# Performance work log

Measured on AMD Instinct MI355X. Metric: run time of the kernel, lower is better.

The kernel has to match this reference:

```python
"""Two layers of a hybrid causal decoder trunk with Hymba-style parallel head groups.

Each layer (x: (BATCH, SEQ, D_MODEL), conditioning c: (BATCH, D_MODEL)):
  1. macaron half-step SwiGLU FFN   x += 1/2 * gate1 * FFN1(adaLN1(RMSNorm(x)))
  2. parallel token mixing          x += gate2 * W_out [A | B | C](adaLN2(RMSNorm(x)) W_in)
       A: stick-breaking attention (4 heads x 64), no positional encoding, strictly causal
       B: LongNet dilated sliding-window attention (4 heads x 64), patterns (128,1),(512,4),(2048,16),
          QK-norm + rotary, patterns merged by their softmax denominators
       C: HGRN2 gated linear recurrence (4 heads, state 128 x 128), per-layer forget lower bound
  3. macaron half-step SwiGLU FFN   x += 1/2 * gate3 * FFN2(adaLN3(RMSNorm(x)))
adaLN: (shift, scale, gate) for the three sub-layers = SiLU(c) W_mod + b_mod.
Output: (BATCH, SEQ, D_MODEL).
"""
import jax, jax.numpy as jnp
from jax import lax

D_MODEL = 1024
BATCH = 2
SEQ = 16384
DEPTH = 2

HEAD_DIM = 64
SB_HEADS = 4
DIL_HEADS = 4
HGRN_HEADS = 4
HGRN_DK = 128
HGRN_DV = 128
SB_WIDTH = SB_HEADS * HEAD_DIM
DIL_WIDTH = DIL_HEADS * HEAD_DIM
HGRN_WIDTH = HGRN_HEADS * HGRN_DV
HGRN_KDIM = HGRN_HEADS * HGRN_DK
MIX_WIDTH = SB_WIDTH + DIL_WIDTH + HGRN_WIDTH
IN_SPLITS = (SB_WIDTH, SB_WIDTH, SB_WIDTH, DIL_WIDTH, DIL_WIDTH, DIL_WIDTH, HGRN_KDIM, HGRN_KDIM, HGRN_WIDTH, HGRN_WIDTH)
IN_WIDTH = 3 * SB_WIDTH + 3 * DIL_WIDTH + 2 * HGRN_KDIM + 2 * HGRN_WIDTH
D_FF = 2816
QBLK = 128
HGRN_CHUNK = 64
DIL_PATTERNS = ((128, 1), (512, 4), (2048, 16))
ROPE_THETA = 10000.0
EPS = 1e-6
LB_FLOOR = 1e-30
NEG_BIG = -1e30
N_MOD = 9
HALF_STEP = 0.5


def _rmsnorm(x):
    xf = x.astype(jnp.float32)
    return (xf * lax.rsqrt(jnp.mean(xf * xf, axis=-1, keepdims=True) + EPS)).astype(x.dtype)


def _split_heads(x, n_heads):
    b, s, w = x.shape
    return x.reshape(b, s, n_heads, w // n_heads).transpose(0, 2, 1, 3)


def _merge_heads(x):
    b, h, s, d = x.shape
    return x.transpose(0, 2, 1, 3).reshape(b, s, h * d)


def _rope(x):
    s, d = x.shape[2], x.shape[3]
    half = d // 2
    inv_freq = ROPE_THETA ** (-jnp.arange(half, dtype=jnp.float32) * 2.0 / d)
    ang = jnp.arange(s, dtype=jnp.float32)[:, None] * inv_freq[None, :]
    cos, sin = jnp.cos(ang), jnp.sin(ang)
    xf = x.astype(jnp.float32)
    x1, x2 = xf[..., :half], xf[..., half:]
    return jnp.concatenate([x1 * cos - x2 * sin, x2 * cos + x1 * sin], axis=-1).astype(x.dtype)


def _swiglu(h, w_gate, w_up, w_down):
    return (jax.nn.silu(h @ w_gate) * (h @ w_up)) @ w_down


def _stick_breaking(q, k, v):
    b, h, s, d = q.shape
    nb = s // QBLK
    qf = q.astype(jnp.float32) * (d ** -0.5)
    kf = k.astype(jnp.float32)
    vf = v.astype(jnp.float32)
    q_blocks = qf.reshape(b, h, nb, QBLK, d).transpose(2, 0, 1, 3, 4)
    starts = jnp.arange(nb, dtype=jnp.int32) * QBLK
    kpos = jnp.arange(s, dtype=jnp.int32)

    def block(args):
        qb, start = args
        z = jnp.einsum('bhqd,bhkd->bhqk', qb, kf)
        qpos = start + jnp.arange(QBLK, dtype=jnp.int32)
        causal = kpos[None, :] < qpos[:, None]
        log_not_beta = jnp.where(causal, jax.nn.log_sigmoid(-z), 0.0)
        tail = lax.cumsum(log_not_beta, axis=3, reverse=True) - log_not_beta
        log_w = jnp.where(causal, jax.nn.log_sigmoid(z) + tail, NEG_BIG)
        w = jnp.exp(log_w)
        return jnp.einsum('bhqk,bhkd->bhqd', w, vf)

    out = lax.map(block, (q_blocks, starts))
    return out.transpose(1, 2, 0, 3, 4).reshape(b, h, s, d)


def _dilated_partial(q, k, v, window, dilation):
    b, h, s, d = q.shape
    steps = window // dilation
    sub_len = -(-s // (QBLK * dilation)) * QBLK
    pad = sub_len * dilation - s
    nb = sub_len // QBLK

    def to_residue(x):
        x = jnp.pad(x.astype(jnp.float32), ((0, 0), (0, 0), (0, pad), (0, 0)))
        x = x.reshape(b, h, sub_len, dilation, d).transpose(0, 1, 3, 2, 4)
        return x.reshape(b, h, dilation, nb, QBLK, d)

    qr, kr, vr = to_residue(q), to_residue(k), to_residue(v)

    def with_prev_block(x):
        prev = jnp.pad(x, ((0, 0), (0, 0), (0, 0), (1, 0), (0, 0), (0, 0)))[:, :, :, :-1]
        return jnp.concatenate([prev, x], axis=4)

    kw, vw = with_prev_block(kr), with_prev_block(vr)
    scores = jnp.einsum('bhrnqd,bhrnkd->bhrnqk', qr, kw)
    a_idx = jnp.arange(QBLK)[:, None]
    k_idx = jnp.arange(2 * QBLK)[None, :]
    dist = a_idx + QBLK - k_idx
    band = (dist >= 0) & (dist <= steps)
    valid = band[None] & ((jnp.arange(nb)[:, None, None] > 0) | (k_idx[None] >= QBLK))
    scores = jnp.where(valid, scores, NEG_BIG)
    mx = jnp.max(scores, axis=-1)
    p = jnp.where(valid, jnp.exp(scores - mx[..., None]), 0.0)
    den = jnp.sum(p, axis=-1)
    num = jnp.einsum('bhrnqk,bhrnkd->bhrnqd', p, vw)

    def back(x):
        x = x.reshape((b, h, dilation, sub_len) + x.shape[5:])
        perm = (0, 1, 3, 2) + tuple(range(4, x.ndim))
        x = x.transpose(perm).reshape((b, h, sub_len * dilation) + x.shape[4:])
        return x[:, :, :s]

    return back(num), back(den), back(mx)


def _dilated_mixture(q, k, v):
    parts = [_dilated_partial(q, k, v, w, r) for (w, r) in DIL_PATTERNS]
    m_all = parts[0][2]
    for _, _, m in parts[1:]:
        m_all = jnp.maximum(m_all, m)
    num = 0.0
    den = 0.0
    for n_i, d_i, m_i in parts:
        scale = jnp.exp(m_i - m_all)
        num = num + n_i * scale[..., None]
        den = den + d_i * scale
    return num / den[..., None]


def _hgrn2_chunkwise(q, k, v, log_f):
    b, h, s, dk = q.shape
    dv = v.shape[-1]
    n = s // HGRN_CHUNK

    def chunks(x):
        return x.astype(jnp.float32).reshape(b, h, n, HGRN_CHUNK, x.shape[-1]).transpose(2, 0, 1, 3, 4)

    qc, kc, vc = chunks(q), chunks(k), chunks(v)
    g_cum = jnp.cumsum(chunks(log_f), axis=3)
    causal = jnp.tril(jnp.ones((HGRN_CHUNK, HGRN_CHUNK), dtype=bool))[:, :, None]

    def step(state, xs):
        qb, kb, vb, gb = xs
        diff = gb[:, :, :, None, :] - gb[:, :, None, :, :]
        decay = jnp.where(causal, jnp.exp(jnp.where(causal, diff, 0.0)), 0.0)
        scores = jnp.einsum('bhtd,bhsd,bhtsd->bhts', qb, kb, decay)
        o = jnp.einsum('bhts,bhsv->bhtv', scores, vb) + jnp.einsum('bhtd,bhdv->bhtv', qb * jnp.exp(gb), state)
        g_last = gb[:, :, -1, :]
        new_state = jnp.exp(g_last)[..., None] * state + jnp.einsum('bhsd,bhsv->bhdv', kb * jnp.exp(g_last[:, :, None, :] - gb), vb)
        return new_state, o

    state0 = jnp.zeros((b, h, dk, dv), jnp.float32)
    _, o = lax.scan(step, state0, (qc, kc, vc, g_cum))
    return o.transpose(1, 2, 0, 3, 4).reshape(b, h, s, dv)


def _hybrid_mixer(h, w_in, w_out, q_norm_g, k_norm_g, hgrn_norm_g, lower_bound):
    dt = h.dtype
    proj = h @ w_in
    offsets = []
    acc = 0
    for wdt in IN_SPLITS[:-1]:
        acc += wdt
        offsets.append(acc)
    qa, ka, va, qd, kd, vd, qh, fh, ih, gh = jnp.split(proj, offsets, axis=-1)

    o_a = _stick_breaking(_split_heads(qa, SB_HEADS), _split_heads(ka, SB_HEADS), _split_heads(va, SB_HEADS))

    qd = _rope(_rmsnorm(_split_heads(qd, DIL_HEADS)) * q_norm_g) * (HEAD_DIM ** -0.5)
    kd = _rope(_rmsnorm(_split_heads(kd, DIL_HEADS)) * k_norm_g)
    o_d = _dilated_mixture(qd, kd, _split_heads(vd, DIL_HEADS))

    lb = lower_bound.reshape(HGRN_HEADS, 1, HGRN_DK).astype(jnp.float32)
    z = _split_heads(fh, HGRN_HEADS).astype(jnp.float32)
    log_f = jnp.logaddexp(jnp.log(jnp.maximum(lb, LB_FLOOR)), jnp.log1p(-lb) + jax.nn.log_sigmoid(z))
    k_h = -jnp.expm1(log_f)
    q_h = jax.nn.silu(_split_heads(qh, HGRN_HEADS))
    o_h = _hgrn2_chunkwise(q_h, k_h, _split_heads(ih, HGRN_HEADS), log_f)
    o_h = _rmsnorm(o_h) * hgrn_norm_g * jax.nn.silu(_split_heads(gh, HGRN_HEADS).astype(jnp.float32))

    y = jnp.concatenate([_merge_heads(o_a).astype(dt), _merge_heads(o_d).astype(dt), _merge_heads(o_h).astype(dt)], axis=-1)
    return y @ w_out


def setup_inputs(seed: int = 0) -> dict:
    key = jax.random.key(seed)
    ks = jax.random.split(key, 16)

    def nrm(k, shape, scale):
        return jax.random.normal(k, shape, jnp.float32) * scale

    return {
        "x": nrm(ks[0], (BATCH, SEQ, D_MODEL), 1.0),
        "c": nrm(ks[1], (BATCH, D_MODEL), 1.0),
        "w_mod": nrm(ks[2], (DEPTH, D_MODEL, N_MOD * D_MODEL), D_MODEL ** -0.5),
        "b_mod": nrm(ks[3], (DEPTH, N_MOD * D_MODEL), 0.02),
        "ffn1_w_gate": nrm(ks[4], (DEPTH, D_MODEL, D_FF), D_MODEL ** -0.5),
        "ffn1_w_up": nrm(ks[5], (DEPTH, D_MODEL, D_FF), D_MODEL ** -0.5),
        "ffn1_w_down": nrm(ks[6], (DEPTH, D_FF, D_MODEL), D_FF ** -0.5),
        "w_in": nrm(ks[7], (DEPTH, D_MODEL, IN_WIDTH), D_MODEL ** -0.5),
        "w_out": nrm(ks[8], (DEPTH, MIX_WIDTH, D_MODEL), MIX_WIDTH ** -0.5),
        "q_norm_g": 1.0 + nrm(ks[9], (DEPTH, HEAD_DIM), 0.02),
        "k_norm_g": 1.0 + nrm(ks[10], (DEPTH, HEAD_DIM), 0.02),
        "hgrn_norm_g": 1.0 + nrm(ks[11], (DEPTH, HGRN_DV), 0.02),
        "hgrn_lb_logits": nrm(ks[12], (DEPTH, HGRN_KDIM), 0.5),
        "ffn2_w_gate": nrm(ks[13], (DEPTH, D_MODEL, D_FF), D_MODEL ** -0.5),
        "ffn2_w_up": nrm(ks[14], (DEPTH, D_MODEL, D_FF), D_MODEL ** -0.5),
        "ffn2_w_down": nrm(ks[15], (DEPTH, D_FF, D_MODEL), D_FF ** -0.5),
    }


def reference(x, c, w_mod, b_mod, ffn1_w_gate, ffn1_w_up, ffn1_w_down, w_in, w_out, q_norm_g, k_norm_g, hgrn_norm_g, hgrn_lb_logits, ffn2_w_gate, ffn2_w_up, ffn2_w_down):
    lb_sm = jax.nn.softmax(hgrn_lb_logits.astype(jnp.float32), axis=0)
    lower_bounds = jnp.clip(jnp.cumsum(lb_sm, axis=0) - lb_sm[0:1], 0.0, 1.0 - EPS)
    for l in range(DEPTH):
        mod = jax.nn.silu(c) @ w_mod[l] + b_mod[l]
        sh1, sc1, g1, sh2, sc2, g2, sh3, sc3, g3 = jnp.split(mod[:, None, :], N_MOD, axis=-1)
        h = _rmsnorm(x) * (1.0 + sc1) + sh1
        x = x + HALF_STEP * g1 * _swiglu(h, ffn1_w_gate[l], ffn1_w_up[l], ffn1_w_down[l])
        h = _rmsnorm(x) * (1.0 + sc2) + sh2
        x = x + g2 * _hybrid_mixer(h, w_in[l], w_out[l], q_norm_g[l], k_norm_g[l], hgrn_norm_g[l], lower_bounds[l])
        h = _rmsnorm(x) * (1.0 + sc3) + sh3
        x = x + HALF_STEP * g3 * _swiglu(h, ffn2_w_gate[l], ffn2_w_up[l], ffn2_w_down[l])
    return x
```

## Files before the change

kernel.hip:

```cpp
#include <hip/hip_runtime.h>
#include <hip/hip_cooperative_groups.h>
#include <cstdio>
#include <cstdint>
namespace cg = cooperative_groups;

typedef unsigned short bf16_t;
typedef short bf16x8 __attribute__((ext_vector_type(8)));
typedef _Float16 f16x8 __attribute__((ext_vector_type(8)));
typedef float f32x2 __attribute__((ext_vector_type(2)));
typedef float f32x4 __attribute__((ext_vector_type(4)));
typedef float f32x16 __attribute__((ext_vector_type(16)));
typedef unsigned u32x2 __attribute__((ext_vector_type(2)));
typedef unsigned u32x4 __attribute__((ext_vector_type(4)));
typedef __bf16 bf16x2_t __attribute__((ext_vector_type(2)));

#define DI __device__ __forceinline__
#define LAS __attribute__((address_space(3)))

constexpr int D_MODEL = 1024, BATCH = 2, SEQ = 16384, DEPTH = 2, D_FF = 2816;
constexpr int M_TOK = BATCH * SEQ;
constexpr int PW = 3584;
constexpr int C_QA = 0, C_KA = 256, C_VA = 512, C_QD = 768, C_KD = 1024, C_VD = 1280, C_QH = 1536, C_FH = 2048, C_IH = 2560, C_GH = 3072;
constexpr int NMOD = 9 * D_MODEL;
constexpr float EPS = 1e-6f;
// ... 318 lines not shown
    for (;;) {
        sum = 0u; cnt = 0u; mine = 0u;
#pragma unroll
        for (unsigned j = 0; j < 16; ++j) { const unsigned c = xb_ld(&bar[XB_XCNT(j)]); sum += c; cnt += (c > 0u) ? 1u : 0u; mine = (j == x) ? c : mine; }
        if (sum == G) break;
        __builtin_amdgcn_s_sleep(1);
        if ((++sp & 255u) == 0u) { if (xb_ld(&bar[XB_TMO])) break; if (sp > XB_SPIN_CAP) { atomicAdd(&bar[XB_TMO], 1u); break; } }
    }
    nloc = mine > 0u ? mine : 1u; nx = cnt > 0u ? cnt : 1u;
}
DI void xcd_barrier(const XcdBarrier& b) {
    asm volatile("s_waitcnt vmcnt(0)" ::: "memory");
    __syncthreads();
    if (threadIdx.x == 0) {
        unsigned* bar = b.bar;
        __builtin_amdgcn_s_waitcnt(0);
        unsigned nloc = b.st[0], nx = b.st[1];
        if (nloc == 0u) { xcd_barrier_complete(bar, b.x, nloc, nx); b.st[0] = nloc; b.st[1] = nx; }
        const unsigned old = xb_add(&bar[XB_XSUB(b.x)], 1u);
        const unsigned gen = old / nloc;
        if (old + 1u == (gen + 1u) * nloc) {
            __builtin_amdgcn_fence(__ATOMIC_RELEASE, "agent");
            asm volatile("s_waitcnt vmcnt(0)" ::: "memory");
            const unsigned og = xb_add(&bar[XB_TOP], 1u);
            const unsigned tg = og / nx;
            if (og + 1u == (tg + 1u) * nx) xb_add(&bar[XB_TOPGEN], 1u);
            else XB_SPIN(xb_ld(&bar[XB_TOPGEN]) == tg, bar);
            __builtin_amdgcn_fence(__ATOMIC_ACQUIRE, "agent");
            xb_add(&bar[XB_XGEN(b.x)], 1u);
            asm volatile("s_waitcnt vmcnt(0)" ::: "memory");
        } else {
            XB_SPIN(xb_ld(&bar[XB_XGEN(b.x)]) == gen, bar);
            __builtin_amdgcn_fence(__ATOMIC_ACQUIRE, "agent");
            asm volatile("s_waitcnt vmcnt(0)" ::: "memory");
        }
    }
    __syncthreads();
}

DI void transpose_item(const float* W, int K, int N, bf16_t* WT, int mode, float* scr, int item, int lane) {
    const int nblk = N / 32, kb = item / nblk, nb = item % nblk, k0 = 64 * kb, n0 = 32 * nb;
    const int drow0 = (mode == 0) ? n0 : ((n0 >> 7) * 256 + (n0 & 127) + (mode == 2 ? 128 : 0));
#pragma unroll 8
    for (int i = 0; i < 32; ++i) { const int kk = 2 * i + (lane >> 5); scr[kk * 33 + (lane & 31)] = W[(size_t)(k0 + kk) * N + n0 + (lane & 31)]; }
    LDS_WAIT(); asm volatile("" ::: "memory");
    const int cch = lane & 7;
#pragma unroll
    for (int j = 0; j < 4; ++j) { const int n = (lane >> 3) + 8 * j; const float* s = scr + (8 * cch) * 33 + n;
        u32x4 o; o.x = pk2(s[0 * 33], s[1 * 33]); o.y = pk2(s[2 * 33], s[3 * 33]); o.z = pk2(s[4 * 33], s[5 * 33]); o.w = pk2(s[6 * 33], s[7 * 33]);
        *(u32x4*)(WT + (size_t)(drow0 + n) * K + k0 + 8 * cch) = o; }
    LDS_WAIT(); asm volatile("" ::: "memory");
}

template <class PT> DI void phase_prep(const PT& p, unsigned char* lds, int gw, int NGW, int wave, int lane) {
    float* scr = (float*)(lds + wave * 16384);
    constexpr int I_G = (D_MODEL / 64) * (D_FF / 32);
    constexpr int I_D = (D_FF / 64) * (D_MODEL / 32);
    constexpr int I_IN = (D_MODEL / 64) * (PW / 32);
    constexpr int I_OUT = (D_MODEL / 64) * (D_MODEL / 32);
    constexpr int I_LAYER = 4 * I_G + 2 * I_D + I_IN + I_OUT;
    constexpr int I_MOD = DEPTH * (NMOD / 64);
    constexpr int NITEMS = I_MOD + 1 + DEPTH * I_LAYER;
    for (int it = gw; it < NITEMS; it += NGW) {
        if (it < I_MOD) {
            const int l = it / (NMOD / 64), n = (it % (NMOD / 64)) * 64 + lane;
            for (int k = lane; k < 2 * D_MODEL; k += 64) scr[k] = silu_f(p.c[k]);
            LDS_WAIT(); asm volatile("" ::: "memory");
            const float* W = p.w_mod + (size_t)l * D_MODEL * NMOD + n;
            float a0 = 0.f, a1 = 0.f;
#pragma unroll 8
            for (int k = 0; k < D_MODEL; ++k) { const float w = W[(size_t)k * NMOD]; a0 += scr[k] * w; a1 += scr[D_MODEL + k] * w; }
            const float bm = p.b_mod[l * NMOD + n];
            float* mod = (float*)(p.ws + WS_MOD);
            mod[(l * 2 + 0) * NMOD + n] = a0 + bm; mod[(l * 2 + 1) * NMOD + n] = a1 + bm;
            LDS_WAIT(); asm volatile("" ::: "memory");
            continue;
        }
        if (it == I_MOD) {
            float* lb = (float*)(p.ws + WS_LB);
            for (int i = lane; i < 512; i += 64) { const float l0 = p.lbl[i], l1 = p.lbl[512 + i]; const float mx = fmaxf(l0, l1);
                const float e0 = __expf(l0 - mx), e1 = __expf(l1 - mx); const float s0 = e0 / (e0 + e1), s1 = e1 / (e0 + e1);
                lb[i] = fminf(fmaxf(s0 - s0, 0.f), 1.0f - EPS); lb[512 + i] = fminf(fmaxf((s0 + s1) - s0, 0.f), 1.0f - EPS); }
            continue;
        }
        int r = it - I_MOD - 1; const int l = r / I_LAYER; r -= l * I_LAYER;
        bf16_t* wl = (bf16_t*)(p.ws + WS_WEIGHTS + (size_t)l * WL_SIZE);
        const size_t o_gu = (size_t)l * D_MODEL * D_FF, o_in = (size_t)l * D_MODEL * PW, o_out = (size_t)l * D_MODEL * D_MODEL;
        if (r < I_G) { transpose_item(p.f1g + o_gu, D_MODEL, D_FF, wl + WL_GU1 / 2, 1, scr, r, lane); continue; } r -= I_G;
        if (r < I_G) { transpose_item(p.f1u + o_gu, D_MODEL, D_FF, wl + WL_GU1 / 2, 2, scr, r, lane); continue; } r -= I_G;
        if (r < I_D) { transpose_item(p.f1d + o_gu, D_FF, D_MODEL, wl + WL_DN1 / 2, 0, scr, r, lane); continue; } r -= I_D;
        if (r < I_IN) { transpose_item(p.w_in + o_in, D_MODEL, PW, wl + WL_IN / 2, 0, scr, r, lane); continue; } r -= I_IN;
        if (r < I_OUT) { transpose_item(p.w_out + o_out, D_MODEL, D_MODEL, wl + WL_OUT / 2, 0, scr, r, lane); continue; } r -= I_OUT;
        if (r < I_G) { transpose_item(p.f2g + o_gu, D_MODEL, D_FF, wl + WL_GU2 / 2, 1, scr, r, lane); continue; } r -= I_G;
        if (r < I_G) { transpose_item(p.f2u + o_gu, D_MODEL, D_FF, wl + WL_GU2 / 2, 2, scr, r, lane); continue; } r -= I_G;
        transpose_item(p.f2d + o_gu, D_FF, D_MODEL, wl + WL_DN2 / 2, 0, scr, r, lane);
    }
}


template <class PT> DI void phase_prep2(const PT& p, unsigned char* ws, int gw, int NGW, int lane) {
    const float* mod = (const float*)(ws + WS_MOD);
    float* SHW = (float*)(ws + WS_SHW);
    for (int it = gw; it < DEPTH * SHW_N; it += NGW) {
        const int l = it / SHW_N, j = it % SHW_N;
        const bf16_t* wl = (const bf16_t*)(ws + WS_WEIGHTS + (size_t)l * WL_SIZE); const bf16_t* row; int shsel;
        if (j < 2 * D_FF) { row = wl + WL_GU1 / 2 + (size_t)j * D_MODEL; shsel = 0; }
        else if (j < 2 * D_FF + PW) { row = wl + WL_IN / 2 + (size_t)(j - 2 * D_FF) * D_MODEL; shsel = 3; }
        else { row = wl + WL_GU2 / 2 + (size_t)(j - 2 * D_FF - PW) * D_MODEL; shsel = 6; }
        const float* sh0 = mod + (size_t)(l * 2) * NMOD + shsel * D_MODEL; const float* sh1 = sh0 + NMOD;
        float a0 = 0.f, a1 = 0.f;
#pragma unroll
        for (int h = 0; h < 2; ++h) { const int k0 = h * 512 + 8 * lane; const u32x4 w = *(const u32x4*)(row + k0);
            const float wv[8] = {bflo(w.x), bfhi(w.x), bflo(w.y), bfhi(w.y), bflo(w.z), bfhi(w.z), bflo(w.w), bfhi(w.w)};
            const f32x4 s00 = *(const f32x4*)(sh0 + k0), s01 = *(const f32x4*)(sh0 + k0 + 4), s10 = *(const f32x4*)(sh1 + k0), s11 = *(const f32x4*)(sh1 + k0 + 4);
#pragma unroll
            for (int e = 0; e < 4; ++e) { a0 += wv[e] * s00[e] + wv[4 + e] * s01[e]; a1 += wv[e] * s10[e] + wv[4 + e] * s11[e]; } }
        a0 = wave_sum(a0, lane); a1 = wave_sum(a1, lane);
        if (lane == 0) { SHW[(size_t)(l * 2 + 0) * SHW_N + j] = a0; SHW[(size_t)(l * 2 + 1) * SHW_N + j] = a1; }
    }
    bf16_t* HB = (bf16_t*)(ws + WS_HB); float* RS = (float*)(ws + WS_RS);
    for (int m = gw; m < M_TOK; m += NGW) {
        const int b = m / SEQ;
        const f32x4* xr = (const f32x4*)(p.x + (size_t)m * D_MODEL) + lane;
        const float* sc = mod + (size_t)b * NMOD + 1 * D_MODEL;
        f32x4 v[4]; float ss = 0.f;
#pragma unroll
        for (int j = 0; j < 4; ++j) { v[j] = xr[64 * j]; ss += (v[j].x * v[j].x + v[j].y * v[j].y) + (v[j].z * v[j].z + v[j].w * v[j].w); }
        ss = wave_sum(ss, lane);
        if (lane == 0) RS[m] = ss;
        u32x2* o8 = (u32x2*)(HB + (size_t)m * D_MODEL) + lane;
#pragma unroll
        for (int j = 0; j < 4; ++j) { const f32x4 h = v[j] * (*((const f32x4*)sc + lane + 64 * j) + 1.0f);
            u32x2 w; w.x = pk2(h.x, h.y); w.y = pk2(h.z, h.w); o8[64 * j] = w; }
    }
}

DI void phase_norm(const float* X, const float* sh, const float* sc, bf16_t* HB, int gw, int NGW, int lane) {
    for (int m = gw; m < M_TOK; m += NGW) {
        const int b = m / SEQ;
        const f32x4* xr = (const f32x4*)(X + (size_t)m * D_MODEL) + lane;
        f32x4 v[4]; float s = 0.f;
#pragma unroll
        for (int j = 0; j < 4; ++j) { v[j] = xr[64 * j]; s += (v[j].x * v[j].x + v[j].y * v[j].y) + (v[j].z * v[j].z + v[j].w * v[j].w); }
        const float r = 1.0f / sqrtf(wave_sum(s, lane) * (1.0f / D_MODEL) + EPS);
        u32x2* o8 = (u32x2*)(HB + (size_t)m * D_MODEL) + lane;
#pragma unroll
        for (int j = 0; j < 4; ++j) {
            const f32x4 scv = *((const f32x4*)(sc + (size_t)b * NMOD) + lane + 64 * j), shv = *((const f32x4*)(sh + (size_t)b * NMOD) + lane + 64 * j);
            const f32x4 h = v[j] * r * (scv + 1.0f) + shv;
            u32x2 w; w.x = pk2(h.x, h.y); w.y = pk2(h.z, h.w); o8[64 * j] = w; }
    }
}

DI void sb_unit(const bf16_t* proj, bf16_t* Y, int b, int hd, int qt, int lane) {
    const int q = lane & 31, hh = lane >> 5;
    const size_t rowbase = (size_t)b * SEQ;
    const bf16_t* qp = proj + (rowbase + qt * 32 + q) * PW + C_QA + hd * 64 + 8 * hh;
    bf16x8 qf[4];
#pragma unroll
    for (int ks = 0; ks < 4; ++ks) qf[ks] = *(const bf16x8*)(qp + 16 * ks);
    f16x8 tf[2];
#pragma unroll
    for (int ks = 0; ks < 2; ++ks)
#pragma unroll
        for (int j = 0; j < 8; ++j) tf[ks][j] = (krow(ks, hh, j) > q) ? (_Float16)1.0f : (_Float16)0.0f;
    f32x16 o0, o1;
#pragma unroll
    for (int i = 0; i < 16; ++i) { o0[i] = 0.f; o1[i] = 0.f; }
    float carry = 0.f;
    const float SC = 0.125f * LOG2E;
    for (int kt = qt; kt >= 0; --kt) {
        const bf16_t* kp = proj + (rowbase + kt * 32 + q) * PW + C_KA + hd * 64 + 8 * hh;
        f32x16 S;
#pragma unroll
        for (int i = 0; i < 16; ++i) S[i] = 0.f;
#pragma unroll
        for (int ks = 0; ks < 4; ++ks) S = MFMA_BF16(*(const bf16x8*)(kp + 16 * ks), qf[ks], S);
        const bf16_t* vp = proj + (rowbase + kt * 32) * PW + C_VA + hd * 64 + q;
        bf16x8 vf[2][2];
#pragma unroll
        for (int ks = 0; ks < 2; ++ks)
#pragma unroll
            for (int j = 0; j < 8; ++j) { const bf16_t* r = vp + (size_t)krow(ks, hh, j) * PW; vf[0][ks][j] = (short)r[0]; vf[1][ks][j] = (short)r[32]; }
        const bool diag = (kt == qt);
        float lnb[16], lw[16]; float tot = 0.f;
#pragma unroll
        for (int i = 0; i < 16; ++i) {
            const float z2 = fminf(S[i] * SC, 100.f);
            const float sp = flog2(1.0f + fexp2(z2));
            const bool valid = !diag || (crow(i, hh) < q);
            lnb[i] = valid ? -sp : 0.f; lw[i] = z2 - sp; tot += lnb[i];
        }
        tot += shx(tot, 32, lane);
        f16x8 lf[2];
#pragma unroll
        for (int ks = 0; ks < 2; ++ks)
#pragma unroll
            for (int j = 0; j < 8; ++j) lf[ks][j] = (_Float16)lnb[8 * ks + j];
        f32x16 T;
#pragma unroll
        for (int i = 0; i < 16; ++i) T[i] = 0.f;
#pragma unroll
        for (int ks = 0; ks < 2; ++ks) T = MFMA_F16(tf[ks], lf[ks], T);
        unsigned pw[8];
#pragma unroll
        for (int i = 0; i < 16; i += 2) {
            const bool v0 = !diag || (crow(i, hh) < q), v1 = !diag || (crow(i + 1, hh) < q);
            const float w0 = v0 ? fexp2(lw[i] + T[i] + carry) : 0.f, w1 = v1 ? fexp2(lw[i + 1] + T[i + 1] + carry) : 0.f;
            pw[i >> 1] = pk2(w0, w1);
        }
        bf16x8 pf[2];
        pf[0] = __builtin_bit_cast(bf16x8, (u32x4){pw[0], pw[1], pw[2], pw[3]});
        pf[1] = __builtin_bit_cast(bf16x8, (u32x4){pw[4], pw[5], pw[6], pw[7]});
#pragma unroll
        for (int ks = 0; ks < 2; ++ks) { o0 = MFMA_BF16(vf[0][ks], pf[ks], o0); o1 = MFMA_BF16(vf[1][ks], pf[ks], o1); }
        carry += tot;
        if (__all(carry < -160.f)) break;
    }
    bf16_t* yp = Y + (rowbase + qt * 32 + q) * D_MODEL + hd * 64 + 4 * hh;
#pragma unroll
    for (int g = 0; g < 4; ++g) {
        u32x2 w0; w0.x = pk2(o0[4 * g], o0[4 * g + 1]); w0.y = pk2(o0[4 * g + 2], o0[4 * g + 3]);
        u32x2 w1; w1.x = pk2(o1[4 * g], o1[4 * g + 1]); w1.y = pk2(o1[4 * g + 2], o1[4 * g + 3]);
        *(u32x2*)(yp + 8 * g) = w0; *(u32x2*)(yp + 32 + 8 * g) = w1;
    }
}

DI void qkprep_token(bf16_t* proj, const float* qg, const float* kg, int m, int lane) {
    const int j = lane & 31, which = lane >> 5;
    const int pos = m % SEQ;
    const float inv_freq = exp2f(-(float)j * (13.287712379549449f / 32.0f));
    const float ang = (float)pos * inv_freq;
    double t = (double)ang * 0.15915494309189535; t -= rint(t);
    const float sn = __builtin_amdgcn_sinf((float)t), cs = __builtin_amdgcn_cosf((float)t);
    const float* g = which ? kg : qg;
    const float g1 = g[j], g2 = g[j + 32];
    const float osc = which ? 1.0f : 0.125f * LOG2E;
    bf16_t* row = proj + (size_t)m * PW + (which ? C_KD : C_QD);
#pragma unroll
    for (int hd = 0; hd < 4; ++hd) {
        const float x1 = bf2f(row[hd * 64 + j]), x2 = bf2f(row[hd * 64 + 32 + j]);
        float ss = x1 * x1 + x2 * x2;
#pragma unroll
        for (int o = 1; o < 32; o <<= 1) ss += shx(ss, o, lane);
        const float r = 1.0f / sqrtf(ss * (1.0f / 64.0f) + EPS);
        const float y1 = x1 * r * g1, y2 = x2 * r * g2;
        const float o1 = (y1 * cs - y2 * sn) * osc, o2 = (y2 * cs + y1 * sn) * osc;
        row[hd * 64 + j] = (bf16_t)(pk2(o1, 0.f) & 0xffffu); row[hd * 64 + 32 + j] = (bf16_t)(pk2(o2, 0.f) & 0xffffu);
    }
}

DI void dil_unit(const bf16_t* proj, bf16_t* pnum, float* pden, int b, int hd, int pat, int rho, int jt, float m2, int lane) {
    const int r = 1 << (2 * pat);
    const int q = lane & 31, hh = lane >> 5;
    const size_t rowbase = (size_t)b * SEQ;
    const size_t rowq = rowbase + (size_t)(32 * jt + q) * r + rho;
    const bf16_t* qp = proj + rowq * PW + C_QD + hd * 64 + 8 * hh;
    bf16x8 qf[4];
#pragma unroll
    for (int ks = 0; ks < 4; ++ks) qf[ks] = *(const bf16x8*)(qp + 16 * ks);
    f32x16 o0, o1;
#pragma unroll
    for (int i = 0; i < 16; ++i) { o0[i] = 0.f; o1[i] = 0.f; }
    float den = 0.f;
    const int kt0 = (jt - 4) > 0 ? (jt - 4) : 0;
    for (int kt = kt0; kt <= jt; ++kt) {
        const bf16_t* kp = proj + (rowbase + (size_t)(32 * kt + q) * r + rho) * PW + C_KD + hd * 64 + 8 * hh;
        f32x16 S;
#pragma unroll
        for (int i = 0; i < 16; ++i) S[i] = 0.f;
#pragma unroll
        for (int ks = 0; ks < 4; ++ks) S = MFMA_BF16(*(const bf16x8*)(kp + 16 * ks), qf[ks], S);
        const bf16_t* vp = proj + (rowbase + (size_t)(32 * kt) * r + rho) * PW + C_VD + hd * 64 + q;
        bf16x8 vf[2][2];
#pragma unroll
        for (int ks = 0; ks < 2; ++ks)
#pragma unroll
            for (int j = 0; j < 8; ++j) { const bf16_t* rr = vp + (size_t)(krow(ks, hh, j) * r) * PW; vf[0][ks][j] = (short)rr[0]; vf[1][ks][j] = (short)rr[32]; }
        const int dbase = 32 * (jt - kt) + q;
        unsigned pw[8];
#pragma unroll
        for (int i = 0; i < 16; i += 2) {
            const int d0 = dbase - crow(i, hh), d1 = dbase - crow(i + 1, hh);
            const float p0 = (d0 >= 0 && d0 <= 128) ? fexp2(S[i] - m2) : 0.f, p1 = (d1 >= 0 && d1 <= 128) ? fexp2(S[i + 1] - m2) : 0.f;
            den += p0 + p1; pw[i >> 1] = pk2(p0, p1);
        }
        bf16x8 pf[2];
        pf[0] = __builtin_bit_cast(bf16x8, (u32x4){pw[0], pw[1], pw[2], pw[3]});
        pf[1] = __builtin_bit_cast(bf16x8, (u32x4){pw[4], pw[5], pw[6], pw[7]});
#pragma unroll
        for (int ks = 0; ks < 2; ++ks) { o0 = MFMA_BF16(vf[0][ks], pf[ks], o0); o1 = MFMA_BF16(vf[1][ks], pf[ks], o1); }
    }
    den += shx(den, 32, lane);
    bf16_t* np = pnum + ((size_t)pat * M_TOK + rowq) * 256 + hd * 64 + 4 * hh;
#pragma unroll
    for (int g = 0; g < 4; ++g) {
        u32x2 w0; w0.x = pk2(o0[4 * g], o0[4 * g + 1]); w0.y = pk2(o0[4 * g + 2], o0[4 * g + 3]);
        u32x2 w1; w1.x = pk2(o1[4 * g], o1[4 * g + 1]); w1.y = pk2(o1[4 * g + 2], o1[4 * g + 3]);
        *(u32x2*)(np + 8 * g) = w0; *(u32x2*)(np + 32 + 8 * g) = w1;
    }
    if (hh == 0) pden[((size_t)pat * M_TOK + rowq) * 4 + hd] = den;
}

DI void dil_merge_row(const bf16_t* pnum, const float* pden, bf16_t* Y, int m, int lane) {
    float n0 = 0.f, n1 = 0.f, n2 = 0.f, n3 = 0.f, d = 0.f;
#pragma unroll
    for (int p = 0; p < 3; ++p) {
        const u32x2 v = *(const u32x2*)(pnum + ((size_t)p * M_TOK + m) * 256 + 4 * lane);
        n0 += bflo(v.x); n1 += bfhi(v.x); n2 += bflo(v.y); n3 += bfhi(v.y);
        d += pden[((size_t)p * M_TOK + m) * 4 + (lane >> 4)];
    }
    const float rd = 1.0f / d;
    u32x2 w; w.x = pk2(n0 * rd, n1 * rd); w.y = pk2(n2 * rd, n3 * rd);
    *(u32x2*)(Y + (size_t)m * D_MODEL + 256 + 4 * lane) = w;
}

constexpr int H_LG = 0;
constexpr int H_QA = 32768;
constexpr int H_KT = H_QA + 17408;
constexpr int H_QB = H_KT + 17408;
constexpr int H_VT = H_QB + 17408;
constexpr int H_KH = H_VT + 18432;
constexpr int H_RED = H_KH + 18432;
static_assert(H_RED + 1024 <= 131072, "HGRN LDS map");

DI void hgrn_front(unsigned char* lds, const bf16_t* proj, const float* lbv  , size_t R0, int hd, int tid) {
    float* LG = (float*)(lds + H_LG);
#pragma unroll
    for (int it = 0; it < 2; ++it) {
        const int c = tid + it * 512, row = c >> 4, ch = c & 15;
        const u32x4 zz = *(const u32x4*)(proj + (R0 + row) * PW + C_FH + hd * 128 + ch * 8);
        const unsigned zw[4] = {zz.x, zz.y, zz.z, zz.w};
#pragma unroll
        for (int e = 0; e < 8; ++e) {
            const float z = (e & 1) ? bfhi(zw[e >> 1]) : bflo(zw[e >> 1]);
            const float lb = lbv[ch * 8 + e];
            const float sig = frcp(1.0f + __expf(-z));
            const float f = fmaxf(lb + (1.0f - lb) * sig, 1e-30f);
            LG[row * 128 + ch * 8 + e] = __logf(f);
        }
    }
    __syncthreads();
    const int d = tid & 127, seg = tid >> 7;
    float run = 0.f;
#pragma unroll
    for (int i = 0; i < 16; ++i) { run += LG[(16 * seg + i) * 128 + d]; LG[(16 * seg + i) * 128 + d] = run; }
    __syncthreads();
    float off = 0.f;
    for (int s2 = 0; s2 < seg; ++s2) off += LG[(16 * s2 + 15) * 128 + d];
    __syncthreads();
    if (seg > 0) {
#pragma unroll
        for (int i = 0; i < 16; ++i) LG[(16 * seg + i) * 128 + d] += off;
    }
    __syncthreads();
}

DI void hgrn_load_vt(unsigned char* lds, const bf16_t* proj, size_t R0, int col0, int tid) {
    const int v = tid & 127, seg = tid >> 7;
    const bf16_t* src = proj + (R0 + 16 * seg) * PW + col0 + v;
    unsigned w[8];
#pragma unroll
    for (int i = 0; i < 8; ++i) w[i] = (unsigned)src[(size_t)(2 * i) * PW] | ((unsigned)src[(size_t)(2 * i + 1) * PW] << 16);
    u32x4* dst = (u32x4*)(lds + H_VT + (v * 72 + 16 * seg) * 2);
    dst[0] = (u32x4){w[0], w[1], w[2], w[3]}; dst[1] = (u32x4){w[4], w[5], w[6], w[7]};
}

DI void hgrn_h1_unit(unsigned char* lds, const bf16_t* proj, const float* lball, bf16_t* ST, float* DEC, int unit, int tid, int wave, int lane) {
    const int bh = unit / NCHUNK, n = unit % NCHUNK, b = bh >> 2, hd = bh & 3;
    const size_t R0 = (size_t)b * SEQ + (size_t)n * 64;
    hgrn_front(lds, proj, lball + hd * 128, R0, hd, tid);
    const float* LG = (const float*)(lds + H_LG);
    {
        const int d = tid & 127, seg = tid >> 7;
        const float glast = LG[63 * 128 + d];
        float gprev = (seg == 0) ? 0.f : LG[(16 * seg - 1) * 128 + d];
        unsigned w[8]; float kh[16];
#pragma unroll
        for (int i = 0; i < 16; ++i) { const float g = LG[(16 * seg + i) * 128 + d]; const float k = 1.0f - __expf(g - gprev); gprev = g; kh[i] = k * __expf(glast - g); }
#pragma unroll
        for (int i = 0; i < 8; ++i) w[i] = pk2(kh[2 * i], kh[2 * i + 1]);
        u32x4* dst = (u32x4*)(lds + H_KH + (d * 72 + 16 * seg) * 2);
        dst[0] = (u32x4){w[0], w[1], w[2], w[3]}; dst[1] = (u32x4){w[4], w[5], w[6], w[7]};
        if (seg == 0) DEC[((size_t)bh * NCHUNK + n) * 128 + d] = __expf(glast);
    }
    hgrn_load_vt(lds, proj, R0, C_IH + hd * 128, tid);
    __syncthreads();
    {
        const int vt = wave >> 1, dt0 = 2 * (wave & 1), l31 = lane & 31, hh = lane >> 5;
        f32x16 a0, a1;
#pragma unroll
        for (int i = 0; i < 16; ++i) { a0[i] = 0.f; a1[i] = 0.f; }
#pragma unroll
        for (int ks = 0; ks < 4; ++ks) {
            const bf16x8 af = *(const bf16x8*)(lds + H_VT + ((32 * vt + l31) * 72 + 16 * ks + 8 * hh) * 2);
            const bf16x8 b0 = *(const bf16x8*)(lds + H_KH + ((32 * dt0 + l31) * 72 + 16 * ks + 8 * hh) * 2);
            const bf16x8 b1 = *(const bf16x8*)(lds + H_KH + ((32 * (dt0 + 1) + l31) * 72 + 16 * ks + 8 * hh) * 2);
            a0 = MFMA_BF16(af, b0, a0); a1 = MFMA_BF16(af, b1, a1);
        }
        bf16_t* st = ST + ((size_t)bh * NCHUNK + n) * 16384;
#pragma unroll
        for (int i = 0; i < 16; ++i) { const int v = 32 * vt + crow(i, hh);
            st[v * 128 + 32 * dt0 + l31] = (bf16_t)(pk2(a0[i], 0.f) & 0xffffu); st[v * 128 + 32 * (dt0 + 1) + l31] = (bf16_t)(pk2(a1[i], 0.f) & 0xffffu); }
    }
    __syncthreads();
}

DI void hgrn_scan(bf16_t* ST, const float* DEC, int gtid  ) {
    const int bh = gtid >> 14, e = gtid & 16383, d = e & 127;
    bf16_t* st = ST + (size_t)bh * NCHUNK * 16384 + e;
    const float* dc = DEC + (size_t)bh * NCHUNK * 128 + d;
    float s = 0.f;
    for (int n0 = 0; n0 < NCHUNK; n0 += 8) {
        float u[8], dd[8];
#pragma unroll
        for (int i = 0; i < 8; ++i) { u[i] = bf2f(st[(size_t)(n0 + i) * 16384]); dd[i] = dc[(n0 + i) * 128]; }
#pragma unroll
        for (int i = 0; i < 8; ++i) { st[(size_t)(n0 + i) * 16384] = (bf16_t)(pk2(s, 0.f) & 0xffffu); s = dd[i] * s + u[i]; }
    }
}

DI void hgrn_h3_unit(unsigned char* lds, const bf16_t* proj, const float* lball, const bf16_t* ST, const float* hng, bf16_t* Y, int unit, int tid, int wave, int lane) {
    const int bh = unit / NCHUNK, n = unit % NCHUNK, b = bh >> 2, hd = bh & 3;
    const size_t R0 = (size_t)b * SEQ + (size_t)n * 64;
    hgrn_front(lds, proj, lball + hd * 128, R0, hd, tid);
    const float* LG = (const float*)(lds + H_LG);
    {
        const int d = tid & 127, seg = tid >> 7;
        const float gm = LG[31 * 128 + d];
        float gprev = (seg == 0) ? 0.f : LG[(16 * seg - 1) * 128 + d];
        bf16_t* QA = (bf16_t*)(lds + H_QA); bf16_t* KT = (bf16_t*)(lds + H_KT); bf16_t* QB = (bf16_t*)(lds + H_QB);
        const bf16_t* qsrc = proj + (R0 + 16 * seg) * PW + C_QH + hd * 128 + d;
#pragma unroll
        for (int i = 0; i < 16; ++i) {
            const int t = 16 * seg + i;
            const float g = LG[t * 128 + d]; const float k = 1.0f - __expf(g - gprev); gprev = g;
            const float qv = silu_f(bf2f(qsrc[(size_t)i * PW]));
            const float e1 = __expf(fminf(g - gm, 80.f)), e2 = __expf(fminf(gm - g, 80.f)), e3 = __expf(g);
            QA[t * 136 + d] = (bf16_t)(pk2(qv * e1, 0.f) & 0xffffu);
            KT[t * 136 + d] = (bf16_t)(pk2(k * e2, 0.f) & 0xffffu);
            QB[t * 136 + d] = (bf16_t)(pk2(qv * e3, 0.f) & 0xffffu);
        }
    }
    hgrn_load_vt(lds, proj, R0, C_IH + hd * 128, tid);
    __syncthreads();
    const int vt = wave >> 1, ti = wave & 1, l31 = lane & 31, hh = lane >> 5;
    f32x16 acc;
#pragma unroll
    for (int i = 0; i < 16; ++i) acc[i] = 0.f;
    {
        const bf16_t* sp = ST + ((size_t)bh * NCHUNK + n) * 16384 + (32 * vt + l31) * 128 + 8 * hh;
#pragma unroll
        for (int ks = 0; ks < 8; ++ks) {
            const bf16x8 af = *(const bf16x8*)(sp + 16 * ks);
            const bf16x8 bfr = *(const bf16x8*)(lds + H_QB + ((32 * ti + l31) * 136 + 16 * ks + 8 * hh) * 2);
            acc = MFMA_BF16(af, bfr, acc);
        }
    }
    for (int si = 0; si <= ti; ++si) {
        f32x16 Sc;
#pragma unroll
        for (int i = 0; i < 16; ++i) Sc[i] = 0.f;
#pragma unroll
        for (int ks = 0; ks < 8; ++ks) {
            const bf16x8 af = *(const bf16x8*)(lds + H_KT + ((32 * si + l31) * 136 + 16 * ks + 8 * hh) * 2);
            const bf16x8 bfr = *(const bf16x8*)(lds + H_QA + ((32 * ti + l31) * 136 + 16 * ks + 8 * hh) * 2);
            Sc = MFMA_BF16(af, bfr, Sc);
        }
        unsigned pw[8];
#pragma unroll
        for (int i = 0; i < 16; i += 2) {
            const bool v0 = (si < ti) || (crow(i, hh) <= l31), v1 = (si < ti) || (crow(i + 1, hh) <= l31);
            pw[i >> 1] = pk2(v0 ? Sc[i] : 0.f, v1 ? Sc[i + 1] : 0.f);
        }
        bf16x8 pf[2];
        pf[0] = __builtin_bit_cast(bf16x8, (u32x4){pw[0], pw[1], pw[2], pw[3]});
        pf[1] = __builtin_bit_cast(bf16x8, (u32x4){pw[4], pw[5], pw[6], pw[7]});
#pragma unroll
        for (int ks = 0; ks < 2; ++ks) {
            const unsigned char* vb = lds + H_VT + ((32 * vt + l31) * 72 + 32 * si + 16 * ks + 4 * hh) * 2;
            const u32x2 lo = *(const u32x2*)vb, hi = *(const u32x2*)(vb + 16);
            const bf16x8 af = __builtin_bit_cast(bf16x8, (u32x4){lo.x, lo.y, hi.x, hi.y});
            acc = MFMA_BF16(af, pf[ks], acc);
        }
    }
    float ss = 0.f;
#pragma unroll
    for (int i = 0; i < 16; ++i) ss += acc[i] * acc[i];
    ss += shx(ss, 32, lane);
    float* RED = (float*)(lds + H_RED);
    if (hh == 0) RED[vt * 64 + 32 * ti + l31] = ss;
    __syncthreads();
    const int t = 32 * ti + l31;
    const float tot = RED[t] + RED[64 + t] + RED[128 + t] + RED[192 + t];
    const float rs = 1.0f / sqrtf(tot * (1.0f / 128.0f) + EPS);
    const bf16_t* gp = proj + (R0 + t) * PW + C_GH + hd * 128 + 32 * vt + 4 * hh;
    bf16_t* yp = Y + (R0 + t) * D_MODEL + 512 + hd * 128 + 32 * vt + 4 * hh;
    const float* gn = hng + 32 * vt + 4 * hh;
#pragma unroll
    for (int g = 0; g < 4; ++g) {
        const u32x2 gv = *(const u32x2*)(gp + 8 * g);
        const f32x4 nn = *(const f32x4*)(gn + 8 * g);
        const float r0 = acc[4 * g] * rs * nn.x * silu_f(bflo(gv.x)), r1 = acc[4 * g + 1] * rs * nn.y * silu_f(bfhi(gv.x));
        const float r2 = acc[4 * g + 2] * rs * nn.z * silu_f(bflo(gv.y)), r3 = acc[4 * g + 3] * rs * nn.w * silu_f(bfhi(gv.y));
        u32x2 w; w.x = pk2(r0, r1); w.y = pk2(r2, r3);
        *(u32x2*)(yp + 8 * g) = w;
    }
    __syncthreads();
}

#define CTX() \
    const __attribute__((address_space(4))) Params* kp_ = (const __attribute__((address_space(4))) Params*)__builtin_amdgcn_kernarg_segment_ptr(); asm volatile("" : "+s"(kp_)); const __attribute__((address_space(4))) Params& p = *kp_; \
    int tid_ = threadIdx.x; asm volatile("" : "+v"(tid_)); const int tid = tid_, lane = tid & 63, wave = __builtin_amdgcn_readfirstlane(tid >> 6); \
    const int G = gridDim.x, bid = blockIdx.x; const int gw = wave * G + bid, NGW = G * 8; unsigned char* ws = p.ws; \
    (void)lane; (void)gw; (void)NGW; (void)ws; (void)tid;
#define WLP(l) ((const bf16_t*)(ws + WS_WEIGHTS + (size_t)(l) * WL_SIZE))
#define MLP(l) ((const float*)(ws + WS_MOD) + (size_t)(l) * 2 * NMOD)

template <class Epi> DI void run_gemm(PG8_LAS unsigned char* glds, const bf16_t* A, const bf16_t* Bt, int N, int K, const Epi E) {
    int G_ = gridDim.x, b_ = blockIdx.x; asm volatile("" : "+s"(G_), "+s"(b_));
    pg8::Gemm g{A, Bt, M_TOK, N, K}; pg8::StaticOrder S; S.init(M_TOK, N, G_, b_);
    GEMMCALL<Epi, pg8::StaticOrder, G_ALIGN, G_SP2>(glds, g, S, E);
}

__global__ void __launch_bounds__(512) fwd_kernel(Params p_unused) {
    extern __shared__ __attribute__((aligned(16))) unsigned char lds[];
    cg::grid_group grid = cg::this_grid();
    PG8_LAS unsigned char* glds = (PG8_LAS unsigned char*)lds;
    { CTX(); if (tid < 2) ((volatile LAS unsigned*)(glds + LDS_MISC))[tid] = 0u;
      if (bid == 0) { unsigned* bw = (unsigned*)(ws + WS_BAR); for (int i = tid; i < XCD_BAR_WORDS; i += 512) bw[i] = 0u; }
      { float* RS = (float*)(ws + WS_RS); for (int i = bid * 512 + tid; i < (DEPTH + 1) * 3 * M_TOK; i += G * 512) RS[i] = 0.f; } }
#ifndef SKIP_PREP
    { CTX(); phase_prep(p, lds, gw, NGW, wave, lane); }
#endif
    grid.sync();
    { CTX(); if (tid == 0) (void)xb_add((unsigned*)(ws + WS_BAR) + XB_XCNT(xb_xcc_id()), 1u); }
#define GRID_BAR() do { CTX(); XcdBarrier xb_; xb_.bar = (unsigned*)(ws + WS_BAR); xb_.x = xb_xcc_id(); xb_.st = (volatile LAS unsigned*)(glds + LDS_MISC); xcd_barrier(xb_); } while (0)
    { CTX(); phase_prep2(p, ws, gw, NGW, lane); }
    GRID_BAR();
#define RSP(l, k) ((float*)(ws + WS_RS) + (size_t)((l) * 3 + (k)) * M_TOK)
#define SHWP(l) ((const float*)(ws + WS_SHW) + (size_t)(l) * 2 * SHW_N)

#pragma unroll 1
    for (int l = 0; l < DEPTH; ++l) {
        { CTX(); run_gemm(glds, (const bf16_t*)(ws + WS_HB), WLP(l) + WL_GU1 / 2, 2 * D_FF, D_MODEL, pg8::EpiSwiGLU{D_FF, l * 3 + 0, l * 2 * SHW_N}); }
        GRID_BAR();
        { CTX(); run_gemm(glds, (const bf16_t*)(ws + WS_ACT), WLP(l) + WL_DN1 / 2, D_MODEL, D_FF, pg8::EpiRes{(l == 0) ? 1 : 0, l * 2 * NMOD + 2 * D_MODEL, l * 2 * NMOD + 4 * D_MODEL, l * 3 + 1, 0.5f}); }
        GRID_BAR();
        { CTX(); run_gemm(glds, (const bf16_t*)(ws + WS_HB), WLP(l) + WL_IN / 2, PW, D_MODEL, pg8::EpiBf16{PW, l * 3 + 1, l * 2 * SHW_N + 2 * D_FF}); }
        GRID_BAR();
#ifndef SKIP_H1
        { CTX(); for (int u = bid; u < 8 * NCHUNK; u += G) hgrn_h1_unit(lds, (const bf16_t*)(ws + WS_ACT), (const float*)(ws + WS_LB) + l * 512, (bf16_t*)(ws + WS_ST), (float*)(ws + WS_DEC), u, tid, wave, lane); }
#endif
#ifndef SKIP_QK
        { CTX(); for (int m = gw; m < M_TOK; m += NGW) qkprep_token((bf16_t*)(ws + WS_ACT), p.qng + l * 64, p.kng + l * 64, m, lane); }
#endif
#ifndef SKIP_SB
        { CTX(); for (int u = gw; u < 8 * (SEQ / 32); u += NGW) { const int bh = u / (SEQ / 32), qt = (SEQ / 32 - 1) - u % (SEQ / 32); sb_unit((const bf16_t*)(ws + WS_ACT), (bf16_t*)(ws + WS_Y), bh >> 2, bh & 3, qt, lane); } }
#endif
        GRID_BAR();
#ifndef SKIP_SCAN
        { CTX(); hgrn_scan((bf16_t*)(ws + WS_ST), (const float*)(ws + WS_DEC), bid * 512 + tid); }
#endif
#ifndef SKIP_DIL
        { CTX();
            float gq = fabsf(p.qng[l * 64 + lane]), gk = fabsf(p.kng[l * 64 + lane]);
#pragma unroll
            for (int o = 1; o < 64; o <<= 1) { gq = fmaxf(gq, shx(gq, o, lane)); gk = fmaxf(gk, shx(gk, o, lane)); }
            const float m2 = 8.0f * gq * gk * LOG2E;
            for (int u = gw; u < 3 * 8 * 512; u += NGW) {
                const int pat = u / 4096, rem = u % 4096, bh = rem / 512, tile = rem % 512;
                const int tpr = 512 >> (2 * pat);
                dil_unit((const bf16_t*)(ws + WS_ACT), (bf16_t*)(ws + WS_PNUM), (float*)(ws + WS_PDEN), bh >> 2, bh & 3, pat, tile / tpr, tile % tpr, m2, lane);
            }
        }
#endif
        GRID_BAR();
#ifndef SKIP_H3
        { CTX(); for (int u = bid; u < 8 * NCHUNK; u += G) hgrn_h3_unit(lds, (const bf16_t*)(ws + WS_ACT), (const float*)(ws + WS_LB) + l * 512, (const bf16_t*)(ws + WS_ST), p.hng + l * 128, (bf16_t*)(ws + WS_Y), u, tid, wave, lane); }
#endif
        { CTX(); for (int m = gw; m < M_TOK; m += NGW) dil_merge_row((const bf16_t*)(ws + WS_PNUM), (const float*)(ws + WS_PDEN), (bf16_t*)(ws + WS_Y), m, lane); }
        GRID_BAR();
        { CTX(); run_gemm(glds, (const bf16_t*)(ws + WS_Y), WLP(l) + WL_OUT / 2, D_MODEL, D_MODEL, pg8::EpiRes{0, l * 2 * NMOD + 5 * D_MODEL, l * 2 * NMOD + 7 * D_MODEL, l * 3 + 2, 1.0f}); }
        GRID_BAR();
        { CTX(); run_gemm(glds, (const bf16_t*)(ws + WS_HB), WLP(l) + WL_GU2 / 2, 2 * D_FF, D_MODEL, pg8::EpiSwiGLU{D_FF, l * 3 + 2, l * 2 * SHW_N + 2 * D_FF + PW}); }
        GRID_BAR();
        { CTX(); run_gemm(glds, (const bf16_t*)(ws + WS_ACT), WLP(l) + WL_DN2 / 2, D_MODEL, D_FF, pg8::EpiRes{0, l * 2 * NMOD + 8 * D_MODEL, ((l + 1 < DEPTH) ? l + 1 : l) * 2 * NMOD + 1 * D_MODEL, (l + 1) * 3 + 0, 0.5f}); }
        GRID_BAR();
    }
}

extern "C" void kernel_launch(void* const* d_in, const int* in_sizes, int n_in, void* d_out, int out_size, void* d_ws, size_t ws_size, hipStream_t stream) {
    static int grid = 0;
    if (grid == 0) {
        if (n_in != 16 || ws_size < WS_END) { fprintf(stderr, "kernel_launch: unexpected n_in %d / ws %zu\n", n_in, ws_size); grid = -1; return; }
        int dev = 0, cus = 0, per_cu = 0;
        hipGetDevice(&dev);
        hipDeviceGetAttribute(&cus, hipDeviceAttributeMultiprocessorCount, dev);
        if (hipFuncSetAttribute((const void*)fwd_kernel, hipFuncAttributeMaxDynamicSharedMemorySize, LDS_BYTES) != hipSuccess) { fprintf(stderr, "kernel_launch: hipFuncSetAttribute failed\n"); grid = -1; return; }
        if (hipOccupancyMaxActiveBlocksPerMultiprocessor(&per_cu, (const void*)fwd_kernel, 512, LDS_BYTES) != hipSuccess || per_cu < 1) { fprintf(stderr, "kernel_launch: occupancy query gave %d\n", per_cu); per_cu = 1; }
        (void)hipGetLastError();
        grid = cus * per_cu;
    }
    if (grid < 0) return;
    Params p{};
    p.x = (const float*)d_in[0]; p.c = (const float*)d_in[1]; p.w_mod = (const float*)d_in[2]; p.b_mod = (const float*)d_in[3];
    p.f1g = (const float*)d_in[4]; p.f1u = (const float*)d_in[5]; p.f1d = (const float*)d_in[6]; p.w_in = (const float*)d_in[7]; p.w_out = (const float*)d_in[8];
    p.qng = (const float*)d_in[9]; p.kng = (const float*)d_in[10]; p.hng = (const float*)d_in[11]; p.lbl = (const float*)d_in[12];
    p.f2g = (const float*)d_in[13]; p.f2u = (const float*)d_in[14]; p.f2d = (const float*)d_in[15];
    p.out = (float*)d_out; p.ws = (unsigned char*)d_ws;
    void* args[] = {&p};
    hipError_t e = hipLaunchCooperativeKernel((const void*)fwd_kernel, dim3(grid), dim3(512), args, LDS_BYTES, stream);
    if (e != hipSuccess) fprintf(stderr, "cooperative launch failed: %s (grid %d)\n", hipGetErrorString(e), grid);
}
```

Baseline: 4.177 ms.

## Stage V tiles through LDS with transposed reads and prefetch next K/V tile

In the stick-breaking and dilated attention units, V is no longer gathered as scalar strided global loads per lane. Each lane now loads vectorized 16-byte K/V rows, stages V into a per-wave double-buffered LDS tile, and builds MFMA operands with ds_read_tr16_b64 transposed reads. The next tile's K and V are loaded ahead of the current tile's compute to hide global latency. This adds LDS use per wave (which may overlap the shared GEMM LDS region) and extra registers for the prefetched tiles, and relies on within-wave ordering with no barriers between the LDS writes and reads.

```diff
diff --git a/kernel.hip b/kernel.hip
--- a/kernel.hip
+++ b/kernel.hip
@@ -494,7 +494,25 @@
     }
 }
 
-DI void sb_unit(const bf16_t* proj, bf16_t* Y, int b, int hd, int qt, int lane) {
+typedef short v4i16_t __attribute__((ext_vector_type(4)));
+constexpr int VT_PITCH = 144;
+constexpr int VT_TILE = 32 * VT_PITCH;
+constexpr int ATT_LDS_PER_WAVE = 2 * VT_TILE;
+DI void v_stage(LAS unsigned char* vt, const u32x4 (&v)[4], int lane) {
+    LAS unsigned char* p = vt + (lane & 31) * VT_PITCH + (lane >> 5) * 16;
+#pragma unroll
+    for (int ks = 0; ks < 4; ++ks) *(LAS u32x4*)(p + 32 * ks) = v[ks];
+}
+DI bf16x8 v_frag(LAS unsigned char* vt, int dt, int ks2, int lane) {
+    const int hh = lane >> 5, blk = (lane >> 4) & 1, q = (lane & 15) >> 2, p = lane & 3;
+    LAS unsigned char* a = vt + (16 * ks2 + 4 * hh + q) * VT_PITCH + (32 * dt + 16 * blk + 4 * p) * 2;
+    const v4i16_t lo = __builtin_amdgcn_ds_read_tr16_b64_v4i16((LAS v4i16_t*)a);
+    const v4i16_t hi = __builtin_amdgcn_ds_read_tr16_b64_v4i16((LAS v4i16_t*)(a + 8 * VT_PITCH));
+    bf16x8 r; r[0] = lo[0]; r[1] = lo[1]; r[2] = lo[2]; r[3] = lo[3]; r[4] = hi[0]; r[5] = hi[1]; r[6] = hi[2]; r[7] = hi[3];
+    return r;
+}
+
+DI void sb_unit(const bf16_t* proj, bf16_t* Y, LAS unsigned char* vl, int b, int hd, int qt, int lane) {
     const int q = lane & 31, hh = lane >> 5;
     const size_t rowbase = (size_t)b * SEQ;
     const bf16_t* qp = proj + (rowbase + qt * 32 + q) * PW + C_QA + hd * 64 + 8 * hh;
@@ -511,19 +529,22 @@
     for (int i = 0; i < 16; ++i) { o0[i] = 0.f; o1[i] = 0.f; }
     float carry = 0.f;
     const float SC = 0.125f * LOG2E;
+    const bf16_t* kvrow = proj + (rowbase + q) * PW + hd * 64 + 8 * hh;
+    bf16x8 kc[4]; u32x4 vc[4];
+#pragma unroll
+    for (int ks = 0; ks < 4; ++ks) { const bf16_t* r = kvrow + (size_t)(32 * qt) * PW + 16 * ks; kc[ks] = *(const bf16x8*)(r + C_KA); vc[ks] = *(const u32x4*)(r + C_VA); }
+    int buf = 0;
+    v_stage(vl, vc, lane);
     for (int kt = qt; kt >= 0; --kt) {
-        const bf16_t* kp = proj + (rowbase + kt * 32 + q) * PW + C_KA + hd * 64 + 8 * hh;
+        bf16x8 kn[4]; u32x4 vn[4];
+        const int ktn = kt > 0 ? kt - 1 : 0;
+#pragma unroll
+        for (int ks = 0; ks < 4; ++ks) { const bf16_t* r = kvrow + (size_t)(32 * ktn) * PW + 16 * ks; kn[ks] = *(const bf16x8*)(r + C_KA); vn[ks] = *(const u32x4*)(r + C_VA); }
         f32x16 S;
 #pragma unroll
         for (int i = 0; i < 16; ++i) S[i] = 0.f;
 #pragma unroll
-        for (int ks = 0; ks < 4; ++ks) S = MFMA_BF16(*(const bf16x8*)(kp + 16 * ks), qf[ks], S);
-        const bf16_t* vp = proj + (rowbase + kt * 32) * PW + C_VA + hd * 64 + q;
-        bf16x8 vf[2][2];
-#pragma unroll
-        for (int ks = 0; ks < 2; ++ks)
-#pragma unroll
-            for (int j = 0; j < 8; ++j) { const bf16_t* r = vp + (size_t)krow(ks, hh, j) * PW; vf[0][ks][j] = (short)r[0]; vf[1][ks][j] = (short)r[32]; }
+        for (int ks = 0; ks < 4; ++ks) S = MFMA_BF16(kc[ks], qf[ks], S);
         const bool diag = (kt == qt);
         float lnb[16], lw[16]; float tot = 0.f;
 #pragma unroll
@@ -554,10 +575,15 @@
         bf16x8 pf[2];
         pf[0] = __builtin_bit_cast(bf16x8, (u32x4){pw[0], pw[1], pw[2], pw[3]});
         pf[1] = __builtin_bit_cast(bf16x8, (u32x4){pw[4], pw[5], pw[6], pw[7]});
-#pragma unroll
-        for (int ks = 0; ks < 2; ++ks) { o0 = MFMA_BF16(vf[0][ks], pf[ks], o0); o1 = MFMA_BF16(vf[1][ks], pf[ks], o1); }
+        LAS unsigned char* vt = vl + buf * VT_TILE;
+#pragma unroll
+        for (int ks = 0; ks < 2; ++ks) { o0 = MFMA_BF16(v_frag(vt, 0, ks, lane), pf[ks], o0); o1 = MFMA_BF16(v_frag(vt, 1, ks, lane), pf[ks], o1); }
         carry += tot;
         if (__all(carry < -160.f)) break;
+        buf ^= 1;
+        v_stage(vl + buf * VT_TILE, vn, lane);
+#pragma unroll
+        for (int ks = 0; ks < 4; ++ks) kc[ks] = kn[ks];
     }
     bf16_t* yp = Y + (rowbase + qt * 32 + q) * D_MODEL + hd * 64 + 4 * hh;
 #pragma unroll
@@ -592,7 +618,7 @@
     }
 }
 
-DI void dil_unit(const bf16_t* proj, bf16_t* pnum, float* pden, int b, int hd, int pat, int rho, int jt, float m2, int lane) {
+DI void dil_unit(const bf16_t* proj, bf16_t* pnum, float* pden, LAS unsigned char* vl, int b, int hd, int pat, int rho, int jt, float m2, int lane) {
     const int r = 1 << (2 * pat);
     const int q = lane & 31, hh = lane >> 5;
     const size_t rowbase = (size_t)b * SEQ;
@@ -606,19 +632,23 @@
     for (int i = 0; i < 16; ++i) { o0[i] = 0.f; o1[i] = 0.f; }
     float den = 0.f;
     const int kt0 = (jt - 4) > 0 ? (jt - 4) : 0;
+    const bf16_t* kvrow = proj + (rowbase + (size_t)q * r + rho) * PW + hd * 64 + 8 * hh;
+    const size_t tstride = (size_t)32 * r * PW;
+    bf16x8 kc[4]; u32x4 vc[4];
+#pragma unroll
+    for (int ks = 0; ks < 4; ++ks) { const bf16_t* rr = kvrow + kt0 * tstride + 16 * ks; kc[ks] = *(const bf16x8*)(rr + C_KD); vc[ks] = *(const u32x4*)(rr + C_VD); }
+    int buf = 0;
+    v_stage(vl, vc, lane);
     for (int kt = kt0; kt <= jt; ++kt) {
-        const bf16_t* kp = proj + (rowbase + (size_t)(32 * kt + q) * r + rho) * PW + C_KD + hd * 64 + 8 * hh;
+        bf16x8 kn[4]; u32x4 vn[4];
+        const int ktn = kt < jt ? kt + 1 : jt;
+#pragma unroll
+        for (int ks = 0; ks < 4; ++ks) { const bf16_t* rr = kvrow + ktn * tstride + 16 * ks; kn[ks] = *(const bf16x8*)(rr + C_KD); vn[ks] = *(const u32x4*)(rr + C_VD); }
         f32x16 S;
 #pragma unroll
         for (int i = 0; i < 16; ++i) S[i] = 0.f;
 #pragma unroll
-        for (int ks = 0; ks < 4; ++ks) S = MFMA_BF16(*(const bf16x8*)(kp + 16 * ks), qf[ks], S);
-        const bf16_t* vp = proj + (rowbase + (size_t)(32 * kt) * r + rho) * PW + C_VD + hd * 64 + q;
-        bf16x8 vf[2][2];
-#pragma unroll
-        for (int ks = 0; ks < 2; ++ks)
-#pragma unroll
-            for (int j = 0; j < 8; ++j) { const bf16_t* rr = vp + (size_t)(krow(ks, hh, j) * r) * PW; vf[0][ks][j] = (short)rr[0]; vf[1][ks][j] = (short)rr[32]; }
+        for (int ks = 0; ks < 4; ++ks) S = MFMA_BF16(kc[ks], qf[ks], S);
         const int dbase = 32 * (jt - kt) + q;
         unsigned pw[8];
 #pragma unroll
@@ -630,8 +660,13 @@
         bf16x8 pf[2];
         pf[0] = __builtin_bit_cast(bf16x8, (u32x4){pw[0], pw[1], pw[2], pw[3]});
         pf[1] = __builtin_bit_cast(bf16x8, (u32x4){pw[4], pw[5], pw[6], pw[7]});
-#pragma unroll
-        for (int ks = 0; ks < 2; ++ks) { o0 = MFMA_BF16(vf[0][ks], pf[ks], o0); o1 = MFMA_BF16(vf[1][ks], pf[ks], o1); }
+        LAS unsigned char* vt = vl + buf * VT_TILE;
+#pragma unroll
+        for (int ks = 0; ks < 2; ++ks) { o0 = MFMA_BF16(v_frag(vt, 0, ks, lane), pf[ks], o0); o1 = MFMA_BF16(v_frag(vt, 1, ks, lane), pf[ks], o1); }
+        buf ^= 1;
+        v_stage(vl + buf * VT_TILE, vn, lane);
+#pragma unroll
+        for (int ks = 0; ks < 4; ++ks) kc[ks] = kn[ks];
     }
     den += shx(den, 32, lane);
     bf16_t* np = pnum + ((size_t)pat * M_TOK + rowq) * 256 + hd * 64 + 4 * hh;
@@ -898,7 +933,7 @@
         { CTX(); for (int m = gw; m < M_TOK; m += NGW) qkprep_token((bf16_t*)(ws + WS_ACT), p.qng + l * 64, p.kng + l * 64, m, lane); }
 #endif
 #ifndef SKIP_SB
-        { CTX(); for (int u = gw; u < 8 * (SEQ / 32); u += NGW) { const int bh = u / (SEQ / 32), qt = (SEQ / 32 - 1) - u % (SEQ / 32); sb_unit((const bf16_t*)(ws + WS_ACT), (bf16_t*)(ws + WS_Y), bh >> 2, bh & 3, qt, lane); } }
+        { CTX(); for (int u = gw; u < 8 * (SEQ / 32); u += NGW) { const int bh = u / (SEQ / 32), qt = (SEQ / 32 - 1) - u % (SEQ / 32); sb_unit((const bf16_t*)(ws + WS_ACT), (bf16_t*)(ws + WS_Y), glds + wave * ATT_LDS_PER_WAVE, bh >> 2, bh & 3, qt, lane); } }
 #endif
         GRID_BAR();
 #ifndef SKIP_SCAN
@@ -913,7 +948,7 @@
             for (int u = gw; u < 3 * 8 * 512; u += NGW) {
                 const int pat = u / 4096, rem = u % 4096, bh = rem / 512, tile = rem % 512;
                 const int tpr = 512 >> (2 * pat);
-                dil_unit((const bf16_t*)(ws + WS_ACT), (bf16_t*)(ws + WS_PNUM), (float*)(ws + WS_PDEN), bh >> 2, bh & 3, pat, tile / tpr, tile % tpr, m2, lane);
+                dil_unit((const bf16_t*)(ws + WS_ACT), (bf16_t*)(ws + WS_PNUM), (float*)(ws + WS_PDEN), glds + wave * ATT_LDS_PER_WAVE, bh >> 2, bh & 3, pat, tile / tpr, tile % tpr, m2, lane);
             }
         }
 #endif
```

After: 4.138 ms. Within noise of the previous version (-0.9%).
